# Kernel tuning notes

Hardware: AMD Instinct MI355X
Metric: run time of the kernel (lower is better)

## Reference

```python
import math
import jax, jax.numpy as jnp
from jax import lax


D_MODEL = 1024
BATCH = 2
SEQ = 8192
DEPTH = 1

N_MEM = 256
POOL_WINDOWS = (2, 4, 8, 16)
POOL_GROUPS = len(POOL_WINDOWS)
POOL_WIDTH = D_MODEL // 2
POOL_GROUP_DIM = POOL_WIDTH // POOL_GROUPS
DA_HEADS = 8
DA_QK_DIM = 64
DA_V_DIM = 2 * DA_QK_DIM
DA_WIDTH = DA_HEADS * DA_V_DIM
Q_BLOCK = 128
XA_HEADS = 4
XA_HEAD_DIM = D_MODEL // XA_HEADS
PEER_HEADS = 8
PEER_N_KEYS = 128
PEER_N_EXPERTS = PEER_N_KEYS * PEER_N_KEYS
PEER_QUERY_DIM = 128
PEER_HALF = PEER_QUERY_DIM // 2
PEER_TOPK = 16
PEER_TOKEN_BLOCK = 128
IN_SPLITS = (POOL_WIDTH, POOL_WIDTH + DA_WIDTH, POOL_WIDTH + 2 * DA_WIDTH,
             POOL_WIDTH + 3 * DA_WIDTH, POOL_WIDTH + 3 * DA_WIDTH + D_MODEL)
IN_WIDTH = POOL_WIDTH + 3 * DA_WIDTH + 2 * D_MODEL
DN_ALPHA = (2 * DEPTH) ** 0.25
DN_BETA = (8 * DEPTH) ** -0.25
LN_EPS = 1e-5
NEG_INF = -1e30


def layer_norm(x, g, b):
    xf = x.astype(jnp.float32)
    mu = jnp.mean(xf, axis=-1, keepdims=True)
    var = jnp.mean(jnp.square(xf - mu), axis=-1, keepdims=True)
    y = (xf - mu) * lax.rsqrt(var + LN_EPS) * g.astype(jnp.float32) + b.astype(jnp.float32)
    return y.astype(x.dtype)


def alibi_slopes(n_heads):
    return jnp.exp2(-8.0 * jnp.arange(1, n_heads + 1, dtype=jnp.float32) / n_heads)


def causal_multiscale_pool(p):
    B_, S_, _ = p.shape
    pf = p.astype(jnp.float32).reshape(B_, S_, POOL_GROUPS, POOL_GROUP_DIM)
    csp = jnp.pad(lax.cumsum(pf, axis=1), ((0, 0), (1, 0), (0, 0), (0, 0)))
    pos = jnp.arange(1, S_ + 1, dtype=jnp.float32)
    outs = []
    for g, w in enumerate(POOL_WINDOWS):
        c = csp[:, :, g]
        lower = jnp.pad(c[:, :S_ - w + 1], ((0, 0), (w - 1, 0), (0, 0)))
        mean = (c[:, 1:] - lower) / jnp.minimum(pos, float(w))[None, :, None]
        outs.append(mean - pf[:, :, g])
    return jnp.stack(outs, axis=2).astype(p.dtype)


def diff_attention(q, k, v, lam, lam_init, subln_w):
    B_, S_, _ = q.shape
    nb = S_ // Q_BLOCK
    kh = k.reshape(B_, S_, DA_HEADS, 2, DA_QK_DIM)
    k1 = kh[:, :, :, 0].transpose(0, 2, 1, 3)
    k2 = kh[:, :, :, 1].transpose(0, 2, 1, 3)
    vh = v.reshape(B_, S_, DA_HEADS, DA_V_DIM).transpose(0, 2, 1, 3)
    qb = q.reshape(B_, nb, Q_BLOCK, DA_HEADS, 2, DA_QK_DIM).transpose(1, 0, 3, 4, 2, 5)
    slopes = alibi_slopes(DA_HEADS)
    kpos = jnp.arange(S_)
    scale = DA_QK_DIM ** -0.5

    def block(args):
        qblk, start = args
        qpos = start + jnp.arange(Q_BLOCK)
        dist = (qpos[:, None] - kpos[None, :]).astype(jnp.float32)
        bias = -slopes[:, None, None] * dist
        causal = dist >= 0

        def probs(qm, km):
            s = jnp.einsum('bhqd,bhkd->bhqk', qm, km).astype(jnp.float32) * scale + bias
            return jax.nn.softmax(jnp.where(causal, s, NEG_INF), axis=-1)

        a = probs(qblk[:, :, 0], k1) - lam * probs(qblk[:, :, 1], k2)
        return jnp.einsum('bhqk,bhkd->bhqd', a.astype(vh.dtype), vh)

    o = lax.map(block, (qb, jnp.arange(nb) * Q_BLOCK))
    of = o.astype(jnp.float32)
    of = of * lax.rsqrt(jnp.mean(jnp.square(of), axis=-1, keepdims=True) + LN_EPS)
    of = of * subln_w.astype(jnp.float32) * (1.0 - lam_init)
    return of.astype(v.dtype).transpose(1, 0, 3, 2, 4).reshape(B_, S_, DA_WIDTH)


def memory_cross_attention(x, mem, w_q, w_kv, w_o):
    B_, S_, _ = x.shape
    m = mem.shape[1]
    q = (x @ w_q).reshape(B_, S_, XA_HEADS, XA_HEAD_DIM)
    kv = (mem @ w_kv).reshape(B_, m, 2, XA_HEADS, XA_HEAD_DIM)
    s = jnp.einsum('bshd,bmhd->bhsm', q, kv[:, :, 0]).astype(jnp.float32) * (XA_HEAD_DIM ** -0.5)
    a = jax.nn.softmax(s, axis=-1)
    o = jnp.einsum('bhsm,bmhd->bshd', a.astype(x.dtype), kv[:, :, 1]).reshape(B_, S_, D_MODEL)
    return o @ w_o


def peer(x, w_q, sub_keys, expert_u, expert_v):
    B_, S_, D = x.shape
    t = x.reshape(-1, D)
    T = t.shape[0]
    q = (t @ w_q).reshape(T, PEER_HEADS, 2, PEER_HALF)
    s = jnp.einsum('thcd,hcnd->thcn', q, sub_keys).astype(jnp.float32)
    sv, si = lax.top_k(s, PEER_TOPK)
    cand = (sv[:, :, 0, :, None] + sv[:, :, 1, None, :]).reshape(T, PEER_HEADS, PEER_TOPK * PEER_TOPK)
    cidx = (si[:, :, 0, :, None] * PEER_N_KEYS + si[:, :, 1, None, :]).reshape(T, PEER_HEADS, PEER_TOPK * PEER_TOPK)
    top_s, top_pos = lax.top_k(cand, PEER_TOPK)
    eidx = jnp.take_along_axis(cidx, top_pos, axis=-1)
    g = jax.nn.softmax(top_s, axis=-1).astype(x.dtype)
    nc = T // PEER_TOKEN_BLOCK

    def block(args):
        tb, ib, gb = args
        act = jax.nn.gelu(jnp.einsum('thkd,td->thk', expert_u[ib], tb), approximate=False)
        return jnp.einsum('thk,thkd->td', gb * act, expert_v[ib])

    y = lax.map(block, (t.reshape(nc, PEER_TOKEN_BLOCK, D),
                        eidx.reshape(nc, PEER_TOKEN_BLOCK, PEER_HEADS, PEER_TOPK),
                        g.reshape(nc, PEER_TOKEN_BLOCK, PEER_HEADS, PEER_TOPK)))
    return y.reshape(B_, S_, D)


def setup_inputs(seed: int = 0) -> dict:
    key = jax.random.key(seed)
    ks = iter(jax.random.split(key, 32))

    def nrm(shape, scale):
        return jax.random.normal(next(ks), shape, jnp.float32) * scale

    def gain(shape):
        return 1.0 + nrm(shape, 0.02)

    L = DEPTH
    return {
        'x': nrm((BATCH, SEQ, D_MODEL), 1.0),
        'mem': nrm((BATCH, N_MEM, D_MODEL), 1.0),
        'w_in': nrm((L, D_MODEL, IN_WIDTH), D_MODEL ** -0.5),
        'pool_w': nrm((L, POOL_GROUPS, POOL_GROUP_DIM, POOL_GROUP_DIM), POOL_GROUP_DIM ** -0.5),
        'pool_scale': gain((L, POOL_WIDTH)),
        'w_br_pool': nrm((L, POOL_WIDTH, D_MODEL), POOL_WIDTH ** -0.5),
        'lambda_q1': nrm((L, DA_QK_DIM), 0.1),
        'lambda_k1': nrm((L, DA_QK_DIM), 0.1),
        'lambda_q2': nrm((L, DA_QK_DIM), 0.1),
        'lambda_k2': nrm((L, DA_QK_DIM), 0.1),
        'subln_w': gain((L, DA_V_DIM)),
        'w_br_attn': nrm((L, DA_WIDTH, D_MODEL), DA_WIDTH ** -0.5),
        'w_out': nrm((L, D_MODEL, D_MODEL), DN_BETA * D_MODEL ** -0.5),
        'ln1_g': gain((L, D_MODEL)),
        'ln1_b': nrm((L, D_MODEL), 0.02),
        'w_cq': nrm((L, D_MODEL, D_MODEL), D_MODEL ** -0.5),
        'w_ckv': nrm((L, D_MODEL, 2 * D_MODEL), D_MODEL ** -0.5),
        'w_co': nrm((L, D_MODEL, D_MODEL), DN_BETA * D_MODEL ** -0.5),
        'ln2_g': gain((L, D_MODEL)),
        'ln2_b': nrm((L, D_MODEL), 0.02),
        'w_pq': nrm((L, D_MODEL, PEER_HEADS * PEER_QUERY_DIM), D_MODEL ** -0.5),
        'sub_keys': nrm((L, PEER_HEADS, 2, PEER_N_KEYS, PEER_HALF), PEER_HALF ** -0.5),
        'expert_u': nrm((L, PEER_N_EXPERTS, D_MODEL), D_MODEL ** -0.5),
        'expert_v': nrm((L, PEER_N_EXPERTS, D_MODEL), DN_BETA * PEER_HEADS ** -0.5),
        'ln3_g': gain((L, D_MODEL)),
        'ln3_b': nrm((L, D_MODEL), 0.02),
    }


def reference(x, mem, w_in, pool_w, pool_scale, w_br_pool, lambda_q1, lambda_k1, lambda_q2, lambda_k2,
              subln_w, w_br_attn, w_out, ln1_g, ln1_b, w_cq, w_ckv, w_co, ln2_g, ln2_b,
              w_pq, sub_keys, expert_u, expert_v, ln3_g, ln3_b):
    B_, S_, _ = x.shape
    for l in range(DEPTH):
        lam_init = 0.8 - 0.6 * math.exp(-0.3 * l)
        h = x @ w_in[l]
        p, q, k, v, gate_p, gate_a = jnp.split(h, IN_SPLITS, axis=-1)
        pooled = causal_multiscale_pool(p)
        y_pool = jnp.einsum('bsgc,gcd->bsgd', pooled, pool_w[l]).reshape(B_, S_, POOL_WIDTH) * pool_scale[l]
        y_pool = y_pool @ w_br_pool[l]
        lam = (jnp.exp(jnp.sum(lambda_q1[l].astype(jnp.float32) * lambda_k1[l].astype(jnp.float32)))
               - jnp.exp(jnp.sum(lambda_q2[l].astype(jnp.float32) * lambda_k2[l].astype(jnp.float32)))
               + lam_init)
        y_attn = diff_attention(q, k, v, lam, lam_init, subln_w[l]) @ w_br_attn[l]
        merged = jax.nn.sigmoid(gate_p) * y_pool + jax.nn.sigmoid(gate_a) * y_attn
        x = layer_norm(DN_ALPHA * x + merged @ w_out[l], ln1_g[l], ln1_b[l])
        x = layer_norm(DN_ALPHA * x + memory_cross_attention(x, mem, w_cq[l], w_ckv[l], w_co[l]), ln2_g[l], ln2_b[l])
        x = layer_norm(DN_ALPHA * x + peer(x, w_pq[l], sub_keys[l], expert_u[l], expert_v[l]), ln3_g[l], ln3_b[l])
    return x
```

## Files before the change

### kernel.hip

```cpp
#include <hip/hip_runtime.h>
#include <hip/hip_cooperative_groups.h>
#include <stdint.h>
#include <cstdio>
namespace cg = cooperative_groups;

#ifndef PROBE_DUP
#define PROBE_DUP -1
#endif
#ifndef MK_MULTI
#define MK_MULTI 0
#endif

#define DI __device__ __forceinline__
typedef unsigned short bf16_t;
typedef short bf16x8 __attribute__((ext_vector_type(8)));
typedef short s16x4 __attribute__((ext_vector_type(4)));
typedef float f32x16 __attribute__((ext_vector_type(16)));
typedef float f32x4 __attribute__((ext_vector_type(4)));
typedef unsigned u32x4 __attribute__((ext_vector_type(4)));
typedef unsigned u32x2 __attribute__((ext_vector_type(2)));
typedef __bf16 bf16x2 __attribute__((ext_vector_type(2)));
typedef float f32x2 __attribute__((ext_vector_type(2)));
#define MFMA32(a, b, c) __builtin_amdgcn_mfma_f32_32x32x16_bf16((a), (b), (c), 0, 0, 0)

// ... 299 lines not shown
            *(u32x4*)(dst + (size_t)(r0 + k) * 1024 + lane * 16) = q;
            if (lane == 0) inv[r0 + k] = m[k] > 0.f ? m[k] / 448.f : 1.f;
        }
    }
}
DI void transpose_cvt(const float* __restrict__ src, int K, int N, bf16_t* __restrict__ dst, unsigned char* smem) {
    float* tl = (float*)smem;
    const int tk = K / 64, tn = N / 64, t = threadIdx.x;
    for (int tile = blockIdx.x; tile < tk * tn; tile += gridDim.x) {
        const int k0 = (tile / tn) * 64, n0 = (tile % tn) * 64;
#pragma unroll
        for (int i = 0; i < 8; ++i) { const int id = t + 512 * i, kk = id >> 6, nn = id & 63; tl[kk * 65 + nn] = src[(size_t)(k0 + kk) * N + n0 + nn]; }
        __syncthreads();
#pragma unroll
        for (int i = 0; i < 4; ++i) { const int id = t + 512 * i, nn = id >> 5, kp = id & 31;
            *(unsigned*)(dst + (size_t)(n0 + nn) * K + k0 + 2 * kp) = pk_bf16(tl[(2 * kp) * 65 + nn], tl[(2 * kp + 1) * 65 + nn]); }
        __syncthreads();
    }
}
DI void phase_prep(const Params& p, unsigned char* smem) {
    unsigned char* ws = p.ws;
    cvt_rows(p.in[I_X], (bf16_t*)(ws + WS_XB), (size_t)T * D / 8);
    cvt_rows(p.in[I_MEM], (bf16_t*)(ws + WS_MEMB), (size_t)512 * 1024 / 8);
    transpose_cvt(p.in[I_WIN], 1024, 5632, (bf16_t*)(ws + WS_WINT), smem);
    transpose_cvt(p.in[I_WBA], 1024, 1024, (bf16_t*)(ws + WS_WBAT), smem);
    transpose_cvt(p.in[I_WOUT], 1024, 1024, (bf16_t*)(ws + WS_WOUTT), smem);
    transpose_cvt(p.in[I_WCQ], 1024, 1024, (bf16_t*)(ws + WS_WCQT), smem);
    transpose_cvt(p.in[I_WCKV], 1024, 2048, (bf16_t*)(ws + WS_WCKVT), smem);
    transpose_cvt(p.in[I_WCO], 1024, 1024, (bf16_t*)(ws + WS_WCOT), smem);
    transpose_cvt(p.in[I_WPQ], 1024, 1024, (bf16_t*)(ws + WS_WPQT), smem);
    {
        const float* pw = p.in[I_POOLW]; const float* ps = p.in[I_POOLS]; const float* wb = p.in[I_WBP];
        bf16_t* wct = (bf16_t*)(ws + WS_WCT);
        float* coef = (float*)smem;
        for (int gc = blockIdx.x; gc < 512; gc += gridDim.x) {
            const int g = gc >> 7;
            __syncthreads();
            if (threadIdx.x < 128) coef[threadIdx.x] = pw[(size_t)gc * 128 + threadIdx.x] * ps[g * 128 + threadIdx.x];
            __syncthreads();
            const float* wp = wb + (size_t)(g * 128) * 1024 + threadIdx.x * 2;
            f32x2 acc = {0.f, 0.f};
#pragma unroll 16
            for (int d = 0; d < 128; ++d) { const f32x2 v = *(const f32x2*)(wp + (size_t)d * 1024); const float c = coef[d]; acc.x += c * v.x; acc.y += c * v.y; }
            wct[(size_t)(threadIdx.x * 2) * 512 + gc] = f2bf(acc.x); wct[(size_t)(threadIdx.x * 2 + 1) * 512 + gc] = f2bf(acc.y);
        }
        __syncthreads();
    }
    {
        const float* sk = p.in[I_KEYS]; bf16_t* kh = (bf16_t*)(ws + WS_KEYH); bf16_t* kl = (bf16_t*)(ws + WS_KEYL);
        for (int i = blockIdx.x * NTHR + threadIdx.x; i < 131072; i += gridDim.x * NTHR) {
            const float v = sk[i]; const bf16_t h = f2bf(v); kh[i] = h; kl[i] = f2bf(v - bf2f(h));
        }
    }
    if (blockIdx.x == 0 && threadIdx.x < 128) ((unsigned*)(ws + WS_CTL))[64 + threadIdx.x] = 0u;
}

#define EPI_FOREACH(...) _Pragma("unroll") for (int ai = 0; ai < 2; ++ai) _Pragma("unroll") for (int m = 0; m < 4; ++m) _Pragma("unroll") for (int bj = 0; bj < 2; ++bj) { \
        const int r = u.pm * 256 + ai * 128 + wr * 64 + m * 16 + fr, c = u.pn * 256 + bj * 128 + wc * 32 + 8 * fq; const f32x4 v0 = acc[ai][bj][m][0], v1 = acc[ai][bj][m][1]; __VA_ARGS__ }
DI u32x4 pk8(const f32x4 a, const f32x4 b) { u32x4 o; o.x = pk_bf16(a[0], a[1]); o.y = pk_bf16(a[2], a[3]); o.z = pk_bf16(b[0], b[1]); o.w = pk_bf16(b[2], b[3]); return o; }

struct EpiInproj {
    static constexpr bool PERM = true, AFTER_DRAIN = false;
    unsigned char* ws; bf16_t* gates;
    DI void operator()(const f32x4 (&acc)[2][2][4][2], const pg8::Unit& u, int wr, int wc, int fr, int fq) const {
        const int col0 = u.pn * 256;
        if (col0 < 512) { bf16_t* o = (bf16_t*)(ws + WS_PB); EPI_FOREACH({ *(u32x4*)(o + (size_t)r * 512 + c) = pk8(v0, v1); }) }
        else if (col0 < 2560) {
            const bool isq = col0 < 1536; const int cb = isq ? 512 : 1536; const float sc = isq ? 0.125f * LOG2E : 1.f;
            bf16_t* o = (bf16_t*)(ws + (isq ? WS_QB : WS_KB)) - cb;
            float mxs[2] = {0.f, 0.f};
            EPI_FOREACH({ const f32x4 a0 = v0 * sc; const f32x4 a1 = v1 * sc; *(u32x4*)(o + (size_t)r * 1024 + c) = pk8(a0, a1);
                float ss = (a0[0] * a0[0] + a0[1] * a0[1]) + (a0[2] * a0[2] + a0[3] * a0[3]) + (a1[0] * a1[0] + a1[1] * a1[1]) + (a1[2] * a1[2] + a1[3] * a1[3]);
                ss += __shfl_xor(ss, 16); ss += __shfl_xor(ss, 32);
                mxs[bj] = fmaxf(mxs[bj], ss); })
            unsigned* nm = (unsigned*)(ws + WS_CTL) + 128 + (isq ? 0 : 32);
#pragma unroll
            for (int bj = 0; bj < 2; ++bj) {
                float m = mxs[bj];
                m = fmaxf(m, __shfl_xor(m, 1)); m = fmaxf(m, __shfl_xor(m, 2)); m = fmaxf(m, __shfl_xor(m, 4)); m = fmaxf(m, __shfl_xor(m, 8));
                if ((threadIdx.x & 63) == 0) atomicMax(nm + ((col0 - cb + 128 * bj + 32 * wc) >> 5), __float_as_uint(m));
            }
        }
        else if (col0 < 3584) { bf16_t* o = (bf16_t*)(ws + WS_VT); EPI_FOREACH({ const int bb = r >> 13, ss = r & 8191, cc = c - 2560; _Pragma("unroll") for (int k = 0; k < 4; ++k) { o[((size_t)(bb * 1024 + cc + k)) * S + ss] = f2bf(v0[k]); o[((size_t)(bb * 1024 + cc + 4 + k)) * S + ss] = f2bf(v1[k]); } }) }
        else { bf16_t* o = gates + (col0 < 4608 ? (ptrdiff_t)-3584 : (ptrdiff_t)((size_t)T * 1024 - 4608));
            EPI_FOREACH({ f32x4 g0, g1;
                _Pragma("unroll") for (int k = 0; k < 4; ++k) { g0[k] = __builtin_amdgcn_rcpf(1.f + __expf(-v0[k])); g1[k] = __builtin_amdgcn_rcpf(1.f + __expf(-v1[k])); }
                *(u32x4*)(o + (size_t)r * 1024 + c) = pk8(g0, g1); }) }
    }
};
struct EpiKv {
    static constexpr bool PERM = true, AFTER_DRAIN = false;
    unsigned char* ws;
    DI void operator()(const f32x4 (&acc)[2][2][4][2], const pg8::Unit& u, int wr, int wc, int fr, int fq) const {
        if (u.pn < 4) { bf16_t* o = (bf16_t*)(ws + WS_KC); EPI_FOREACH({ *(u32x4*)(o + (size_t)r * 1024 + c) = pk8(v0, v1); }) }
        else { bf16_t* o = (bf16_t*)(ws + WS_VCT);
            EPI_FOREACH({ const int b = r >> 8, mm = r & 255, cc = c - 1024;
                _Pragma("unroll") for (int k = 0; k < 4; ++k) { o[((size_t)(b * 1024 + cc + k)) * 256 + mm] = f2bf(v0[k]); o[((size_t)(b * 1024 + cc + 4 + k)) * 256 + mm] = f2bf(v1[k]); } }) }
    }
};
template <int MODE> struct EpiN1024 {
    static constexpr bool PERM = true, AFTER_DRAIN = false;
    const float* resid; float* outf; bf16_t* outb; const bf16_t* gate; float scale;
    DI void operator()(const f32x4 (&acc)[2][2][4][2], const pg8::Unit& u, int wr, int wc, int fr, int fq) const {
        EPI_FOREACH({ const size_t o = (size_t)r * 1024 + c;
            if (MODE == 0) { const f32x4 x0 = *(const f32x4*)(resid + o), x1 = *(const f32x4*)(resid + o + 4); *(u32x4*)(outb + o) = pk8(x0 * DN_ALPHA + v0, x1 * DN_ALPHA + v1); }
            else if (MODE == 5) { const u32x4 g = *(const u32x4*)(gate + o); f32x4 x0, x1; x0[0] = bflo(g.x); x0[1] = bfhi(g.x); x0[2] = bflo(g.y); x0[3] = bfhi(g.y); x1[0] = bflo(g.z); x1[1] = bfhi(g.z); x1[2] = bflo(g.w); x1[3] = bfhi(g.w);
                *(u32x4*)(outb + o) = pk8(x0 * DN_ALPHA + v0, x1 * DN_ALPHA + v1); }
            else if (MODE == 1) *(u32x4*)(outb + o) = pk8(v0 * scale, v1 * scale);
            else if (MODE == 2) { *(f32x4*)(outf + o) = v0; *(f32x4*)(outf + o + 4) = v1; }
            else { const u32x4 g = *(const u32x4*)(gate + o); f32x4 y0, y1;
                y0[0] = v0[0] * bflo(g.x); y0[1] = v0[1] * bfhi(g.x); y0[2] = v0[2] * bflo(g.y); y0[3] = v0[3] * bfhi(g.y);
                y1[0] = v1[0] * bflo(g.z); y1[1] = v1[1] * bfhi(g.z); y1[2] = v1[2] * bflo(g.w); y1[3] = v1[3] * bfhi(g.w);
                if (MODE == 4) { const u32x4 mo = *(const u32x4*)(outb + o);
                    y0[0] += bflo(mo.x); y0[1] += bfhi(mo.x); y0[2] += bflo(mo.y); y0[3] += bfhi(mo.y); y1[0] += bflo(mo.z); y1[1] += bfhi(mo.z); y1[2] += bflo(mo.w); y1[3] += bfhi(mo.w); }
                *(u32x4*)(outb + o) = pk8(y0, y1); } })
    }
};
struct KvOrder {
    int c;
    DI bool next(int i, pg8::Unit& u) const { if (i != 0 || c < 128 || c >= 144) return false; const int j = c - 128; u.pm = j & 1; u.pn = j >> 1; return true; }
    DI void a_ready(const pg8::Unit&) const {}
    DI void done(const pg8::Unit&) const {}
};
#define LDS3(p) ((__attribute__((address_space(3))) unsigned char*)(p))

DI void phase_inproj(const Params& p, unsigned char* smem) {
    unsigned char* ws = p.ws;
    { pg8::Gemm g{(const bf16_t*)(ws + WS_XB), (const bf16_t*)(ws + WS_WINT), T, 5632, 1024}; pg8::StaticOrder so; so.init(T, 5632, (int)gridDim.x, (int)blockIdx.x);
      EpiInproj e{ws, (bf16_t*)(ws + WS_EU)};
      pg8::gemm_phase<EpiInproj, pg8::StaticOrder, true, true>(LDS3(smem), g, so, e); }
    __syncthreads();
    { pg8::Gemm g{(const bf16_t*)(ws + WS_MEMB), (const bf16_t*)(ws + WS_WCKVT), 512, 2048, 1024}; KvOrder ko{(int)blockIdx.x};
      EpiKv e{ws};
      pg8::gemm_phase<EpiKv, KvOrder, true, true>(LDS3(smem), g, ko, e); }
}

DI void pooled_pass(const Params& p) {
    const bf16_t* pb = (const bf16_t*)(p.ws + WS_PB); bf16_t* po = (bf16_t*)(p.ws + WS_POOL);
    for (int i = blockIdx.x * NTHR + threadIdx.x; i < T * 64; i += gridDim.x * NTHR) {
        const int tok = i >> 6, c8 = i & 63, s = tok & (S - 1), g = c8 >> 4, wnd = 2 << g;
        const int n = (s + 1 < wnd) ? s + 1 : wnd;
        float sum[8];
#pragma unroll
        for (int j = 0; j < 8; ++j) sum[j] = 0.f;
        u32x4 self;
        for (int k = 0; k < n; ++k) {
            const u32x4 v = *(const u32x4*)(pb + (size_t)(tok - k) * 512 + c8 * 8);
            if (k == 0) self = v;
            sum[0] += bflo(v.x); sum[1] += bfhi(v.x); sum[2] += bflo(v.y); sum[3] += bfhi(v.y); sum[4] += bflo(v.z); sum[5] += bfhi(v.z); sum[6] += bflo(v.w); sum[7] += bfhi(v.w);
        }
        const float inv = 1.f / (float)n;
        u32x4 o;
        o.x = pk_bf16(sum[0] * inv - bflo(self.x), sum[1] * inv - bfhi(self.x)); o.y = pk_bf16(sum[2] * inv - bflo(self.y), sum[3] * inv - bfhi(self.y));
        o.z = pk_bf16(sum[4] * inv - bflo(self.z), sum[5] * inv - bfhi(self.z)); o.w = pk_bf16(sum[6] * inv - bflo(self.w), sum[7] * inv - bfhi(self.w));
        *(u32x4*)(po + (size_t)tok * 512 + c8 * 8) = o;
    }
}

DI void attn_unit(const Params& p, int b, int h, int qb, int kt0, float mfix, float lam, unsigned char* smem) {
    const bf16_t* QB = (const bf16_t*)(p.ws + WS_QB); const bf16_t* KB = (const bf16_t*)(p.ws + WS_KB); const bf16_t* VT = (const bf16_t*)(p.ws + WS_VT);
    bf16_t* DA = (bf16_t*)p.out;
    const int t = threadIdx.x, lane = t & 63, w = t >> 6, map = w & 1, qg = w >> 1, hh = lane >> 5, ln = lane & 31;
    const int q0 = qb * 128, qpos = q0 + qg * 32 + ln;
    const float slope2 = exp2f(-(float)(h + 1)) * LOG2E;
    bf16x8 bq[4];
#pragma unroll
    for (int ks = 0; ks < 4; ++ks) bq[ks] = *(const bf16x8*)(QB + (size_t)(b * S + qpos) * 1024 + h * 128 + map * 64 + ks * 16 + hh * 8);
    f32x16 O[4];
#pragma unroll
    for (int k = 0; k < 4; ++k)
#pragma unroll
        for (int i = 0; i < 16; ++i) O[k][i] = 0.f;
    float l_run = 0.f;
    const int ntiles = 2 * qb + 2;
    u32x4 rk0[2], rv0[2], rk1[2], rv1[2];
#define A_LOAD(kt, rk, rv) { _Pragma("unroll") for (int i = 0; i < 2; ++i) { const int id = t + 512 * i, r = (id >> 3) & 63, c = id & 7; \
                         rk[i] = *(const u32x4*)(KB + (size_t)(b * S + (kt) * 64 + r) * 1024 + h * 128 + i * 64 + c * 8); } \
                     _Pragma("unroll") for (int i = 0; i < 2; ++i) { const int id = t + 512 * i, r = id >> 3, c = id & 7; \
                         rv[i] = *(const u32x4*)(VT + (size_t)((b * 8 + h) * 128 + r) * S + (kt) * 64 + c * 8); } }
#define A_STORE(buf, rk, rv) { unsigned char* sb_ = smem + (buf) * 36864; \
                     _Pragma("unroll") for (int i = 0; i < 2; ++i) { const int id = t + 512 * i, r = (id >> 3) & 63, c = id & 7; *(u32x4*)(sb_ + i * 9216 + swp(r, c)) = rk[i]; } \
                     _Pragma("unroll") for (int i = 0; i < 2; ++i) { const int id = t + 512 * i, r = id >> 3, c = id & 7; unsigned char* d_ = sb_ + 18432 + r * 144 + (c >> 1) * 32 + (c & 1) * 8; \
                         u32x2 lo_; lo_.x = rv[i].x; lo_.y = rv[i].y; u32x2 hi_; hi_.x = rv[i].z; hi_.y = rv[i].w; *(u32x2*)(d_) = lo_; *(u32x2*)(d_ + 16) = hi_; } }
    auto compute = [&](const int kt) __attribute__((always_inline)) {
        const int cur = kt & 1;
        const unsigned char* sK = smem + cur * 36864 + map * 9216;
        const unsigned char* sV = smem + cur * 36864 + 18432;
        const int koff = kt * 64 + 4 * hh;
        const float nmref = slope2 * (float)(koff - qpos) - mfix;
        f32x16 s[2];
#pragma unroll
        for (int sub = 0; sub < 2; ++sub)
#pragma unroll
            for (int i = 0; i < 16; ++i) s[sub][i] = fmaf(slope2, (float)(sub * 32 + (i & 3) + 8 * (i >> 2)), nmref);
        __builtin_amdgcn_s_setprio(1);
#pragma unroll
        for (int sub = 0; sub < 2; ++sub) {
#pragma unroll
            for (int ks = 0; ks < 4; ++ks) { const int r = sub * 32 + ln, c = 2 * ks + hh; const bf16x8 a = *(const bf16x8*)(sK + swp(r, c)); s[sub] = MFMA32(a, bq[ks], s[sub]); }
        }
        __builtin_amdgcn_s_setprio(0);
        float ps = 0.f;
        if (kt >= ntiles - 2) {
#pragma unroll
            for (int sub = 0; sub < 2; ++sub)
#pragma unroll
                for (int i = 0; i < 16; ++i) { const int c = sub * 32 + (i & 3) + 8 * (i >> 2); const float v = (c + koff > qpos) ? -1e30f : s[sub][i]; const float e = fexp2(v); s[sub][i] = e; ps += e; }
        } else {
#pragma unroll
            for (int sub = 0; sub < 2; ++sub)
#pragma unroll
                for (int i = 0; i < 16; ++i) { const float e = fexp2(s[sub][i]); s[sub][i] = e; ps += e; }
        }
        l_run += ps;
// ... 110 lines not shown
        int kt0 = 0;
        { const float lim = (float)(qb * 128 - 63) - dskip;
          if (lim > 0.f) kt0 = (int)ceilf(lim * (1.f / 64.f)); }
        if (kt0 > 2 * qb) kt0 = 2 * qb;
        attn_unit(p, bh >> 3, h, qb, kt0, bq, lam, smem);
    }
}

template <int MODE>
DI void phase_gemm1024(const bf16_t* A, const bf16_t* Bt, int K, const float* resid, float* outf, bf16_t* outb, const bf16_t* gate, float scale, unsigned char* smem) {
    pg8::Gemm g{A, Bt, T, 1024, K}; pg8::StaticOrder so; so.init(T, 1024, (int)gridDim.x, (int)blockIdx.x);
    EpiN1024<MODE> e{resid, outf, outb, gate, scale};
    pg8::gemm_phase<EpiN1024<MODE>, pg8::StaticOrder, true, true>(LDS3(smem), g, so, e);
}

DI void phase_ln(const bf16_t* xs, const float* g, const float* bta, bf16_t* outb) {
    const int lane = threadIdx.x & 63, w = threadIdx.x >> 6;
    for (int row = blockIdx.x * 8 + w; row < T; row += gridDim.x * 8) {
        const bf16_t* xr = xs + (size_t)row * 1024;
        f32x4 v[4]; float s = 0.f;
#pragma unroll
        for (int i = 0; i < 4; ++i) { const u32x2 xb = *(const u32x2*)(xr + i * 256 + lane * 4); v[i][0] = bflo(xb.x); v[i][1] = bfhi(xb.x); v[i][2] = bflo(xb.y); v[i][3] = bfhi(xb.y); s += (v[i][0] + v[i][1]) + (v[i][2] + v[i][3]); }
#pragma unroll
        for (int o = 32; o >= 1; o >>= 1) s += __shfl_xor(s, o);
        const float mu = s * (1.f / 1024.f); float q = 0.f;
#pragma unroll
        for (int i = 0; i < 4; ++i)
#pragma unroll
            for (int j = 0; j < 4; ++j) { const float d = v[i][j] - mu; q += d * d; }
#pragma unroll
        for (int o = 32; o >= 1; o >>= 1) q += __shfl_xor(q, o);
        const float rs = rsqrtf(q * (1.f / 1024.f) + LN_EPS);
#pragma unroll
        for (int i = 0; i < 4; ++i) {
            const int c = i * 256 + lane * 4;
            const f32x4 gg = *(const f32x4*)(g + c), bb = *(const f32x4*)(bta + c);
            f32x4 y;
#pragma unroll
            for (int j = 0; j < 4; ++j) y[j] = (v[i][j] - mu) * rs * gg[j] + bb[j];
            u32x2 ob; ob.x = pk_bf16(y[0], y[1]); ob.y = pk_bf16(y[2], y[3]);
            *(u32x2*)(outb + (size_t)row * 1024 + c) = ob;
        }
    }
}

DI int swz2(int r, int c) { return r * 528 + (c << 4); }
DI void phase_xattn(const Params& p, unsigned char* smem, int tile, int h) {
    const bf16_t* QC = (const bf16_t*)(p.ws + WS_QB); const bf16_t* KC = (const bf16_t*)(p.ws + WS_KC); const bf16_t* VCT = (const bf16_t*)(p.ws + WS_VCT);
    bf16_t* OC = (bf16_t*)(p.ws + WS_PB);
    const int t = threadIdx.x, lane = t & 63, w = t >> 6, hh = lane >> 5, ln = lane & 31;
    {
        const int tok0 = tile * 256, b = tok0 / S;
        const int tok = tok0 + w * 32 + ln;
        u32x4 rr[4];
#define X_LOAD(st) { _Pragma("unroll") for (int i = 0; i < 4; ++i) { const int id = t + 512 * i, r = id >> 5, c = id & 31; \
                         rr[i] = ((st) < 8) ? *(const u32x4*)(KC + (size_t)(b * 256 + ((st) & 3) * 64 + r) * 1024 + h * 256 + c * 8) \
                                            : *(const u32x4*)(VCT + (size_t)(b * 1024 + h * 256 + ((st) - 8) * 64 + r) * 256 + c * 8); } }
#define X_STORE(buf) { unsigned char* sb_ = smem + (buf) * 33792; _Pragma("unroll") for (int i = 0; i < 4; ++i) { const int id = t + 512 * i, r = id >> 5, c = id & 31; *(u32x4*)(sb_ + swz2(r, c)) = rr[i]; } }
        bf16x8 bqr[16];
#pragma unroll
        for (int ks = 0; ks < 16; ++ks) bqr[ks] = *(const bf16x8*)(QC + (size_t)tok * 1024 + h * 256 + ks * 16 + hh * 8);
        X_LOAD(0); X_STORE(0);
        __syncthreads();
        bf16x8 pf[8][2];
        float mx = -1e30f, psum = 0.f, inv_l = 0.f;
#pragma unroll
        for (int st = 0; st < 12; ++st) {
            const int cur = st & 1;
            if (st + 1 < 12) X_LOAD(st + 1);
            const unsigned char* sb = smem + cur * 33792;
            if (st < 8) {
#pragma unroll
                for (int sub = 0; sub < 2; ++sub) {
                    f32x16 a16;
#pragma unroll
                    for (int i = 0; i < 16; ++i) a16[i] = 0.f;
#pragma unroll
                    for (int ks = 0; ks < 16; ++ks) {
                        const bf16x8 bq = bqr[ks];
                        const int r = sub * 32 + ln, c = 2 * ks + hh;
                        const bf16x8 a = *(const bf16x8*)(sb + swz2(r, c));
                        a16 = MFMA32(a, bq, a16);
                    }
                    if (st < 4) {
#pragma unroll
                        for (int i = 0; i < 16; ++i) mx = fmaxf(mx, a16[i]);
                    } else {
#pragma unroll
                        for (int i = 0; i < 16; ++i) { a16[i] = fexp2(a16[i] - mx); psum += a16[i]; }
#pragma unroll
                        for (int s2 = 0; s2 < 2; ++s2) {
                            u32x4 q; q.x = pk_bf16(a16[8 * s2], a16[8 * s2 + 1]); q.y = pk_bf16(a16[8 * s2 + 2], a16[8 * s2 + 3]);
                            q.z = pk_bf16(a16[8 * s2 + 4], a16[8 * s2 + 5]); q.w = pk_bf16(a16[8 * s2 + 6], a16[8 * s2 + 7]);
                            pf[(st & 3) * 2 + sub][s2] = __builtin_bit_cast(bf16x8, q);
                        }
                    }
                }
                if (st == 3) mx = fmaxf(mx, __shfl_xor(mx, 32));
                if (st == 7) { psum += __shfl_xor(psum, 32); inv_l = 1.f / psum; }
            } else {
#pragma unroll
                for (int blk = 0; blk < 2; ++blk) {
                    f32x16 o16;
#pragma unroll
                    for (int i = 0; i < 16; ++i) o16[i] = 0.f;
#pragma unroll
                    for (int k = 0; k < 8; ++k)
#pragma unroll
                        for (int s2 = 0; s2 < 2; ++s2) {
                            const int r = blk * 32 + ln, ch = k * 4 + 2 * s2;
                            const s16x4 lo = *(const s16x4*)(sb + swz2(r, ch) + 8 * hh), hi = *(const s16x4*)(sb + swz2(r, ch + 1) + 8 * hh);
                            const bf16x8 va = __builtin_shufflevector(lo, hi, 0, 1, 2, 3, 4, 5, 6, 7);
                            o16 = MFMA32(va, pf[k][s2], o16);
                        }
#pragma unroll
                    for (int g = 0; g < 4; ++g) {
                        const int dv = (st - 8) * 64 + blk * 32 + 8 * g + 4 * hh;
                        u32x2 v; v.x = pk_bf16(o16[4 * g] * inv_l, o16[4 * g + 1] * inv_l); v.y = pk_bf16(o16[4 * g + 2] * inv_l, o16[4 * g + 3] * inv_l);
                        *(u32x2*)(OC + (size_t)tok * 1024 + h * 256 + dv) = v;
                    }
                }
            }
            if (st + 1 < 12) X_STORE(cur ^ 1);
            __syncthreads();
        }
#undef X_LOAD
#undef X_STORE
    }
}

DI int sortable(float v) { int b = __float_as_int(v); return b ^ ((b >> 31) & 0x7fffffff); }
#define CE_DESC(a, b) { const int hi_ = max(a, b), lo_ = min(a, b); a = hi_; b = lo_; }
template <int N> DI void bitonic_sort_desc(int (&k)[N]) {
#pragma unroll
    for (int sz = 2; sz <= N; sz <<= 1)
#pragma unroll
        for (int j = sz >> 1; j > 0; j >>= 1)
#pragma unroll
            for (int i = 0; i < N; ++i) {
                const int l = i ^ j;
                if (l > i) { if ((i & sz) == 0) { CE_DESC(k[i], k[l]); } else { CE_DESC(k[l], k[i]); } }
            }
}
DI void merge_top16(int (&a)[16], const int (&b)[16]) {
#pragma unroll
    for (int i = 0; i < 16; ++i) a[i] = max(a[i], b[15 - i]);
#pragma unroll
    for (int j = 8; j > 0; j >>= 1)
#pragma unroll
        for (int i = 0; i < 16; ++i) { const int l = i ^ j; if (l > i) CE_DESC(a[i], a[l]); }
}
__constant__ unsigned char PEER_CAND[64] = {
    0x00,0x01,0x02,0x03,0x04,0x05,0x06,0x07,0x08,0x09,0x0a,0x0b,0x0c,0x0d,0x0e,0x0f,
    0x10,0x11,0x12,0x13,0x14,0x15,0x16,0x17, 0x20,0x21,0x22,0x23,0x24, 0x30,0x31,0x32,0x33, 0x40,0x41,0x42, 0x50,0x51, 0x60,0x61, 0x70,0x71,
    0x80,0x90,0xa0,0xb0,0xc0,0xd0,0xe0,0xf0,
    0xff,0xff,0xff,0xff,0xff,0xff,0xff,0xff,0xff,0xff,0xff,0xff,0xff,0xff };
DI void phase_route(const Params& p, unsigned char* smem, int pm, int pn) {
    const float* PQ = (const float*)(p.ws + WS_PB);
    const bf16_t* KH = (const bf16_t*)(p.ws + WS_KEYH); const bf16_t* KL = (const bf16_t*)(p.ws + WS_KEYL);
    int* EIDX = (int*)(p.ws + WS_EIDX); float* GW = (float*)(p.ws + WS_GW);
    constexpr int SCP = 132;
    float* sc = (float*)smem;
    float* lval = (float*)(smem + 64 * 2 * SCP * 4);
    int* lidx = (int*)(lval + 64 * 2 * 16);
    const int t = threadIdx.x, lane = t & 63, w = t >> 6, hh = lane >> 5, ln = lane & 31;
    for (int uu = 0; uu < 8; ++uu) {
        const int tile = pm * 4 + (uu >> 1), h = pn * 2 + (uu & 1), t0 = tile * 64;
        {
            const int c = w & 1, ts = (w >> 1) & 1, kh2 = w >> 2;
            const int tok = t0 + ts * 32 + ln;
            bf16x8 qh[4], ql[4];
#pragma unroll
            for (int ks = 0; ks < 4; ++ks) {
                const float* qp = PQ + (size_t)tok * 1024 + h * 128 + c * 64 + ks * 16 + hh * 8;
                const f32x4 a = *(const f32x4*)qp, bb = *(const f32x4*)(qp + 4);
                u32x4 hv, lv;
// ... 242 lines not shown
                V_IDX(n + 3, eB_lo, eB_hi);
                consume(tqB, scB, n + 1);
            }
#undef V_IDX
#undef V_TBL
        }
    }
}

DI void phase_ln3(const Params& p) {
    const bf16_t* X2B = (const bf16_t*)(p.ws + WS_XB);
    const float* g3 = p.in[I_LN3G]; const float* b3 = p.in[I_LN3B];
    const int lane = threadIdx.x & 63, w = threadIdx.x >> 6;
    for (int row = blockIdx.x * 8 + w; row < T; row += gridDim.x * 8) {
        float* yr = p.out + (size_t)row * 1024; const bf16_t* ys = (const bf16_t*)(p.ws + WS_PB) + (size_t)row * 1024; const bf16_t* xr = X2B + (size_t)row * 1024;
        f32x4 v[4]; float s = 0.f;
#pragma unroll
        for (int i = 0; i < 4; ++i) { const u32x2 ab = *(const u32x2*)(xr + i * 256 + lane * 4); f32x4 a; a[0] = bflo(ab.x); a[1] = bfhi(ab.x); a[2] = bflo(ab.y); a[3] = bfhi(ab.y); const u32x2 yb = *(const u32x2*)(ys + i * 256 + lane * 4); f32x4 y; y[0] = bflo(yb.x); y[1] = bfhi(yb.x); y[2] = bflo(yb.y); y[3] = bfhi(yb.y);
#pragma unroll
            for (int j = 0; j < 4; ++j) { v[i][j] = DN_ALPHA * a[j] + y[j]; s += v[i][j]; } }
#pragma unroll
        for (int o = 32; o >= 1; o >>= 1) s += __shfl_xor(s, o);
        const float mu = s * (1.f / 1024.f); float q = 0.f;
#pragma unroll
        for (int i = 0; i < 4; ++i)
#pragma unroll
            for (int j = 0; j < 4; ++j) { const float d = v[i][j] - mu; q += d * d; }
#pragma unroll
        for (int o = 32; o >= 1; o >>= 1) q += __shfl_xor(q, o);
        const float rs = rsqrtf(q * (1.f / 1024.f) + LN_EPS);
#pragma unroll
        for (int i = 0; i < 4; ++i) {
            const int c = i * 256 + lane * 4;
            const f32x4 gg = *(const f32x4*)(g3 + c), bb = *(const f32x4*)(b3 + c);
            f32x4 y;
#pragma unroll
            for (int j = 0; j < 4; ++j) y[j] = (v[i][j] - mu) * rs * gg[j] + bb[j];
            *(f32x4*)(yr + c) = y;
        }
    }
}

DI void run_phase(const Params& p, int ph, unsigned char* smem, int rep) {
    unsigned char* ws = p.ws;
    bf16_t* XS = (bf16_t*)(ws + WS_KB);
    switch (ph) {
    case 0: phase_prep(p, smem); break;
    case 1: phase_inproj(p, smem); break;
    case 2: break;
    case 3: if (rep == 0) phase_mix_a(p);
            phase_mix(p, smem, rep); break;
    case 4: phase_gemm1024<3>((const bf16_t*)(ws + WS_POOL), (const bf16_t*)(ws + WS_WCT), 512, nullptr, nullptr, (bf16_t*)(ws + WS_QB), (const bf16_t*)(ws + WS_EU), 1.f, smem);
            __syncthreads();
            phase_gemm1024<4>((const bf16_t*)p.out, (const bf16_t*)(ws + WS_WBAT), 1024, nullptr, nullptr, (bf16_t*)(ws + WS_QB), (const bf16_t*)(ws + WS_EV), 1.f, smem); break;
    case 5: break;
    case 6: phase_gemm1024<5>((const bf16_t*)(ws + WS_QB), (const bf16_t*)(ws + WS_WOUTT), 1024, nullptr, nullptr, XS, (const bf16_t*)(ws + WS_XB), 1.f, smem); break;
    case 7: phase_ln(XS, p.in[I_LN1G], p.in[I_LN1B], (bf16_t*)(ws + WS_XB)); break;
    case 8: { phase_gemm1024<1>((const bf16_t*)(ws + WS_XB), (const bf16_t*)(ws + WS_WCQT), 1024, nullptr, nullptr, (bf16_t*)(ws + WS_QB), nullptr, 0.0625f * LOG2E, smem);
              pg8::StaticOrder so; so.init(T, 1024, (int)gridDim.x, (int)blockIdx.x); pg8::Unit un;
              __syncthreads();
              if (so.next(0, un)) phase_xattn(p, smem, un.pm, un.pn); } break;
    case 9: break;
    case 10: phase_gemm1024<5>((const bf16_t*)(ws + WS_PB), (const bf16_t*)(ws + WS_WCOT), 1024, nullptr, nullptr, XS, (const bf16_t*)(ws + WS_XB), 1.f, smem); break;
    case 11: phase_ln(XS, p.in[I_LN2G], p.in[I_LN2B], (bf16_t*)(ws + WS_XB));
             cvt_rows_fp8(p.in[I_EU], ws + WS_EU, (float*)(ws + WS_SU)); cvt_rows_fp8(p.in[I_EV], ws + WS_EV, (float*)(ws + WS_SV)); break;
    case 12: { phase_gemm1024<2>((const bf16_t*)(ws + WS_XB), (const bf16_t*)(ws + WS_WPQT), 1024, nullptr, (float*)(ws + WS_PB), nullptr, nullptr, 1.f, smem);
               pg8::StaticOrder so; so.init(T, 1024, (int)gridDim.x, (int)blockIdx.x); pg8::Unit un;
               __syncthreads();
               if (so.next(0, un)) phase_route(p, smem, un.pm, un.pn); } break;
    case 13: break;
    case 14: phase_peer_u(p, smem, rep); break;
    case 15: phase_peer_w(p); break;
    case 16: phase_peer_v(p, smem, rep); break;
    case 17: phase_ln3(p); break;
    default: break;
    }
}

__global__ void __launch_bounds__(NTHR) fwd_megakernel(Params p) {
    extern __shared__ __attribute__((aligned(16))) unsigned char smem[];
    unsigned* bar = (unsigned*)(p.ws + WS_CTL + 16384);
    __shared__ uint4 xb_words;
    if (threadIdx.x == 0) xb_words = make_uint4(0u, 0u, 0u, 0u);
    __syncthreads();
    const XcdBarrier xb = xcd_barrier_post(bar, (volatile LAS unsigned*)&xb_words);
#define RUN_PH(n) if (p.ph_lo <= (n) && (n) < p.ph_hi) { for (int rep = 0; rep < ((n) == PROBE_DUP ? 2 : 1); ++rep) { run_phase(p, (n), smem, rep); \
        if ((n) + 1 < p.ph_hi || rep + 1 < ((n) == PROBE_DUP ? 2 : 1)) { if (p.use_cg) cg::this_grid().sync(); else xcd_barrier(xb); } } }
    RUN_PH(0) RUN_PH(1) RUN_PH(3) RUN_PH(4) RUN_PH(6) RUN_PH(7) RUN_PH(8) RUN_PH(10) RUN_PH(11) RUN_PH(12) RUN_PH(14) RUN_PH(15) RUN_PH(16) RUN_PH(17)
#undef RUN_PH
}

extern "C" void kernel_launch(void* const* d_in, const int* in_sizes, int n_in, void* d_out, int out_size, void* d_ws, size_t ws_size, hipStream_t stream) {
    static int grid = 0;
    if (grid == 0) {
        int dev = 0, cus = 0, per_cu = 0;
        hipGetDevice(&dev);
        hipDeviceGetAttribute(&cus, hipDeviceAttributeMultiprocessorCount, dev);
        if (hipFuncSetAttribute((const void*)fwd_megakernel, hipFuncAttributeMaxDynamicSharedMemorySize, LDS_BYTES) != hipSuccess) { fprintf(stderr, "hipFuncSetAttribute failed\n"); grid = -1; return; }
        if (hipOccupancyMaxActiveBlocksPerMultiprocessor(&per_cu, (const void*)fwd_megakernel, NTHR, LDS_BYTES) != hipSuccess || per_cu < 1) { fprintf(stderr, "occupancy query failed (%d)\n", per_cu); per_cu = 1; }
        (void)hipGetLastError();
        grid = cus * 1;
        if (n_in != 26 || ws_size < WS_END) { fprintf(stderr, "kernel_launch: unexpected n_in %d / ws_size %zu\n", n_in, ws_size); grid = -1; return; }
    }
    if (grid < 0) return;
    Params p{};
    for (int i = 0; i < 26; ++i) p.in[i] = (const float*)d_in[i];
    p.out = (float*)d_out; p.ws = (unsigned char*)d_ws; p.use_cg = 0; p.pad = 0;
    hipMemsetAsync((char*)d_ws + WS_CTL, 0, 32768, stream);
#if MK_MULTI
// ... 12 lines not shown
```

Before: 1.464 ms.

## Use norm-bound softmax max in memory cross-attention, dropping max-finding pass

The KV projection epilogue now records per-head maximum squared key norms via atomics. The cross-attention uses a Cauchy-Schwarz bound from the query norm and these key norms as a fixed softmax offset. This replaces the separate max-finding pass over the 256 memory keys, so the kernel streams K once instead of twice and the stage loop drops from 12 to 8 steps. The diff-attention output buffer and the residual source in the output-projection GEMM are also rerouted. The loose bound risks exp2 underflow in bf16 when scores sit far below it.

```diff
diff --git a/kernel.hip b/kernel.hip
--- a/kernel.hip
+++ b/kernel.hip
@@ -375,7 +375,7 @@
             const float v = sk[i]; const bf16_t h = f2bf(v); kh[i] = h; kl[i] = f2bf(v - bf2f(h));
         }
     }
-    if (blockIdx.x == 0 && threadIdx.x < 128) ((unsigned*)(ws + WS_CTL))[64 + threadIdx.x] = 0u;
+    if (blockIdx.x == 0 && threadIdx.x < 192) ((unsigned*)(ws + WS_CTL))[64 + threadIdx.x] = 0u;
 }
 
 #define EPI_FOREACH(...) _Pragma("unroll") for (int ai = 0; ai < 2; ++ai) _Pragma("unroll") for (int m = 0; m < 4; ++m) _Pragma("unroll") for (int bj = 0; bj < 2; ++bj) { \
@@ -415,7 +415,15 @@
     static constexpr bool PERM = true, AFTER_DRAIN = false;
     unsigned char* ws;
     DI void operator()(const f32x4 (&acc)[2][2][4][2], const pg8::Unit& u, int wr, int wc, int fr, int fq) const {
-        if (u.pn < 4) { bf16_t* o = (bf16_t*)(ws + WS_KC); EPI_FOREACH({ *(u32x4*)(o + (size_t)r * 1024 + c) = pk8(v0, v1); }) }
+        if (u.pn < 4) { bf16_t* o = (bf16_t*)(ws + WS_KC); float mxs[2] = {0.f, 0.f};
+            EPI_FOREACH({ *(u32x4*)(o + (size_t)r * 1024 + c) = pk8(v0, v1);
+                float ss = (v0[0] * v0[0] + v0[1] * v0[1]) + (v0[2] * v0[2] + v0[3] * v0[3]) + (v1[0] * v1[0] + v1[1] * v1[1]) + (v1[2] * v1[2] + v1[3] * v1[3]);
+                ss += __shfl_xor(ss, 16); ss += __shfl_xor(ss, 32); mxs[bj] = fmaxf(mxs[bj], ss); })
+            unsigned* nmk = (unsigned*)(ws + WS_CTL) + 128 + 64 + (u.pm * 4 + u.pn) * 8;
+#pragma unroll
+            for (int bj = 0; bj < 2; ++bj) { float m = mxs[bj];
+                m = fmaxf(m, __shfl_xor(m, 1)); m = fmaxf(m, __shfl_xor(m, 2)); m = fmaxf(m, __shfl_xor(m, 4)); m = fmaxf(m, __shfl_xor(m, 8));
+                if ((threadIdx.x & 63) == 0) atomicMax(nmk + 4 * bj + wc, __float_as_uint(m)); } }
         else { bf16_t* o = (bf16_t*)(ws + WS_VCT);
             EPI_FOREACH({ const int b = r >> 8, mm = r & 255, cc = c - 1024;
                 _Pragma("unroll") for (int k = 0; k < 4; ++k) { o[((size_t)(b * 1024 + cc + k)) * 256 + mm] = f2bf(v0[k]); o[((size_t)(b * 1024 + cc + 4 + k)) * 256 + mm] = f2bf(v1[k]); } }) }
@@ -482,7 +490,7 @@
 
 DI void attn_unit(const Params& p, int b, int h, int qb, int kt0, float mfix, float lam, unsigned char* smem) {
     const bf16_t* QB = (const bf16_t*)(p.ws + WS_QB); const bf16_t* KB = (const bf16_t*)(p.ws + WS_KB); const bf16_t* VT = (const bf16_t*)(p.ws + WS_VT);
-    bf16_t* DA = (bf16_t*)p.out;
+    bf16_t* DA = (bf16_t*)(p.ws + WS_XB);
     const int t = threadIdx.x, lane = t & 63, w = t >> 6, map = w & 1, qg = w >> 1, hh = lane >> 5, ln = lane & 31;
     const int q0 = qb * 128, qpos = q0 + qg * 32 + ln;
     const float slope2 = exp2f(-(float)(h + 1)) * LOG2E;
@@ -699,52 +707,57 @@
     {
         const int tok0 = tile * 256, b = tok0 / S;
         const int tok = tok0 + w * 32 + ln;
+        float kmax2 = 0.f;
+        { const unsigned* nmk = (const unsigned*)(p.ws + WS_CTL) + 128 + 64 + (b * 4 + h) * 8;
+#pragma unroll
+          for (int j = 0; j < 8; ++j) kmax2 += __uint_as_float(nmk[j]); }
         u32x4 rr[4];
 #define X_LOAD(st) { _Pragma("unroll") for (int i = 0; i < 4; ++i) { const int id = t + 512 * i, r = id >> 5, c = id & 31; \
-                         rr[i] = ((st) < 8) ? *(const u32x4*)(KC + (size_t)(b * 256 + ((st) & 3) * 64 + r) * 1024 + h * 256 + c * 8) \
-                                            : *(const u32x4*)(VCT + (size_t)(b * 1024 + h * 256 + ((st) - 8) * 64 + r) * 256 + c * 8); } }
+                         rr[i] = ((st) < 4) ? *(const u32x4*)(KC + (size_t)(b * 256 + (st) * 64 + r) * 1024 + h * 256 + c * 8) \
+                                            : *(const u32x4*)(VCT + (size_t)(b * 1024 + h * 256 + ((st) - 4) * 64 + r) * 256 + c * 8); } }
 #define X_STORE(buf) { unsigned char* sb_ = smem + (buf) * 33792; _Pragma("unroll") for (int i = 0; i < 4; ++i) { const int id = t + 512 * i, r = id >> 5, c = id & 31; *(u32x4*)(sb_ + swz2(r, c)) = rr[i]; } }
         bf16x8 bqr[16];
-#pragma unroll
-        for (int ks = 0; ks < 16; ++ks) bqr[ks] = *(const bf16x8*)(QC + (size_t)tok * 1024 + h * 256 + ks * 16 + hh * 8);
+        float qss = 0.f;
+#pragma unroll
+        for (int ks = 0; ks < 16; ++ks) {
+            const u32x4 v = *(const u32x4*)(QC + (size_t)tok * 1024 + h * 256 + ks * 16 + hh * 8);
+            qss += bflo(v.x) * bflo(v.x) + bfhi(v.x) * bfhi(v.x) + bflo(v.y) * bflo(v.y) + bfhi(v.y) * bfhi(v.y)
+                 + bflo(v.z) * bflo(v.z) + bfhi(v.z) * bfhi(v.z) + bflo(v.w) * bflo(v.w) + bfhi(v.w) * bfhi(v.w);
+            bqr[ks] = __builtin_bit_cast(bf16x8, v);
+        }
+        qss += __shfl_xor(qss, 32);
+        const float nref = -1.01f * sqrtf(qss * kmax2);
         X_LOAD(0); X_STORE(0);
         __syncthreads();
         bf16x8 pf[8][2];
-        float mx = -1e30f, psum = 0.f, inv_l = 0.f;
-#pragma unroll
-        for (int st = 0; st < 12; ++st) {
+        float psum = 0.f, inv_l = 0.f;
+#pragma unroll
+        for (int st = 0; st < 8; ++st) {
             const int cur = st & 1;
-            if (st + 1 < 12) X_LOAD(st + 1);
+            if (st + 1 < 8) X_LOAD(st + 1);
             const unsigned char* sb = smem + cur * 33792;
-            if (st < 8) {
+            if (st < 4) {
 #pragma unroll
                 for (int sub = 0; sub < 2; ++sub) {
                     f32x16 a16;
 #pragma unroll
-                    for (int i = 0; i < 16; ++i) a16[i] = 0.f;
+                    for (int i = 0; i < 16; ++i) a16[i] = nref;
 #pragma unroll
                     for (int ks = 0; ks < 16; ++ks) {
-                        const bf16x8 bq = bqr[ks];
                         const int r = sub * 32 + ln, c = 2 * ks + hh;
                         const bf16x8 a = *(const bf16x8*)(sb + swz2(r, c));
-                        a16 = MFMA32(a, bq, a16);
+                        a16 = MFMA32(a, bqr[ks], a16);
                     }
-                    if (st < 4) {
-#pragma unroll
-                        for (int i = 0; i < 16; ++i) mx = fmaxf(mx, a16[i]);
-                    } else {
-#pragma unroll
-                        for (int i = 0; i < 16; ++i) { a16[i] = fexp2(a16[i] - mx); psum += a16[i]; }
-#pragma unroll
-                        for (int s2 = 0; s2 < 2; ++s2) {
-                            u32x4 q; q.x = pk_bf16(a16[8 * s2], a16[8 * s2 + 1]); q.y = pk_bf16(a16[8 * s2 + 2], a16[8 * s2 + 3]);
-                            q.z = pk_bf16(a16[8 * s2 + 4], a16[8 * s2 + 5]); q.w = pk_bf16(a16[8 * s2 + 6], a16[8 * s2 + 7]);
-                            pf[(st & 3) * 2 + sub][s2] = __builtin_bit_cast(bf16x8, q);
-                        }
+#pragma unroll
+                    for (int i = 0; i < 16; ++i) { a16[i] = fexp2(a16[i]); psum += a16[i]; }
+#pragma unroll
+                    for (int s2 = 0; s2 < 2; ++s2) {
+                        u32x4 q; q.x = pk_bf16(a16[8 * s2], a16[8 * s2 + 1]); q.y = pk_bf16(a16[8 * s2 + 2], a16[8 * s2 + 3]);
+                        q.z = pk_bf16(a16[8 * s2 + 4], a16[8 * s2 + 5]); q.w = pk_bf16(a16[8 * s2 + 6], a16[8 * s2 + 7]);
+                        pf[st * 2 + sub][s2] = __builtin_bit_cast(bf16x8, q);
                     }
                 }
-                if (st == 3) mx = fmaxf(mx, __shfl_xor(mx, 32));
-                if (st == 7) { psum += __shfl_xor(psum, 32); inv_l = 1.f / psum; }
+                if (st == 3) { psum += __shfl_xor(psum, 32); inv_l = 1.f / psum; }
             } else {
 #pragma unroll
                 for (int blk = 0; blk < 2; ++blk) {
@@ -762,13 +775,13 @@
                         }
 #pragma unroll
                     for (int g = 0; g < 4; ++g) {
-                        const int dv = (st - 8) * 64 + blk * 32 + 8 * g + 4 * hh;
+                        const int dv = (st - 4) * 64 + blk * 32 + 8 * g + 4 * hh;
                         u32x2 v; v.x = pk_bf16(o16[4 * g] * inv_l, o16[4 * g + 1] * inv_l); v.y = pk_bf16(o16[4 * g + 2] * inv_l, o16[4 * g + 3] * inv_l);
                         *(u32x2*)(OC + (size_t)tok * 1024 + h * 256 + dv) = v;
                     }
                 }
             }
-            if (st + 1 < 12) X_STORE(cur ^ 1);
+            if (st + 1 < 8) X_STORE(cur ^ 1);
             __syncthreads();
         }
 #undef X_LOAD
@@ -1117,9 +1130,9 @@
             phase_mix(p, smem, rep); break;
     case 4: phase_gemm1024<3>((const bf16_t*)(ws + WS_POOL), (const bf16_t*)(ws + WS_WCT), 512, nullptr, nullptr, (bf16_t*)(ws + WS_QB), (const bf16_t*)(ws + WS_EU), 1.f, smem);
             __syncthreads();
-            phase_gemm1024<4>((const bf16_t*)p.out, (const bf16_t*)(ws + WS_WBAT), 1024, nullptr, nullptr, (bf16_t*)(ws + WS_QB), (const bf16_t*)(ws + WS_EV), 1.f, smem); break;
+            phase_gemm1024<4>((const bf16_t*)(ws + WS_XB), (const bf16_t*)(ws + WS_WBAT), 1024, nullptr, nullptr, (bf16_t*)(ws + WS_QB), (const bf16_t*)(ws + WS_EV), 1.f, smem); break;
     case 5: break;
-    case 6: phase_gemm1024<5>((const bf16_t*)(ws + WS_QB), (const bf16_t*)(ws + WS_WOUTT), 1024, nullptr, nullptr, XS, (const bf16_t*)(ws + WS_XB), 1.f, smem); break;
+    case 6: phase_gemm1024<0>((const bf16_t*)(ws + WS_QB), (const bf16_t*)(ws + WS_WOUTT), 1024, p.in[I_X], nullptr, XS, nullptr, 1.f, smem); break;
     case 7: phase_ln(XS, p.in[I_LN1G], p.in[I_LN1B], (bf16_t*)(ws + WS_XB)); break;
     case 8: { phase_gemm1024<1>((const bf16_t*)(ws + WS_XB), (const bf16_t*)(ws + WS_WCQT), 1024, nullptr, nullptr, (bf16_t*)(ws + WS_QB), nullptr, 0.0625f * LOG2E, smem);
               pg8::StaticOrder so; so.init(T, 1024, (int)gridDim.x, (int)blockIdx.x); pg8::Unit un;
```

New measurement: 1.444 ms. No clear change (-1.4%).
